# Kernel optimization log

Measured on AMD Instinct MI355X. Metric: run time of the kernel, lower is better.

Reference implementation:

```python
import math
import jax, jax.numpy as jnp
from jax import lax

D_MODEL = 1024
BATCH = 8
SEQ = 8192
DEPTH = 1

GRID_W = 64
CTX_LEN = 256
MIX_WIDTH = D_MODEL
SSM_WIDTH = MIX_WIDTH // 2
SSM_GROUP = 16
SSM_GROUPS = SSM_WIDTH // SSM_GROUP
SSM_STATE = 64
ATTN_WIDTH = MIX_WIDTH - SSM_WIDTH
DIFF_HEADS = 4
DIFF_HEAD_DIM = ATTN_WIDTH // (2 * DIFF_HEADS)
ROT_FREQS = DIFF_HEAD_DIM // 4
ROPE_BASE = 10000.0
IN_WIDTH = SSM_WIDTH + 3 * ATTN_WIDTH
D_FF = 128 * ((8 * D_MODEL // 3 + 127) // 128)
Q_BLOCK = 128
N_MOD = 9
EPS = 1e-6


def rms_norm(x, g):
    xf = x.astype(jnp.float32)
    y = xf * lax.rsqrt(jnp.mean(xf * xf, axis=-1, keepdims=True) + EPS)
    return (y * g.astype(jnp.float32)).astype(x.dtype)


def adaln(h, g, mod, i):
    return rms_norm(h, g) * (1.0 + mod[:, :, 3 * i + 1]) + mod[:, :, 3 * i]


def swiglu(h, w_in, w_out):
    gate, up = jnp.split(h @ w_in, 2, axis=-1)
    return (jax.nn.silu(gate) * up) @ w_out


def axial_rope_tables(rows):
    row = jnp.repeat(jnp.arange(rows, dtype=jnp.float32), GRID_W)
    col = jnp.tile(jnp.arange(GRID_W, dtype=jnp.float32), rows)
    inv_freq = ROPE_BASE ** (-jnp.arange(ROT_FREQS, dtype=jnp.float32) / ROT_FREQS)
    ang = jnp.stack([row[:, None] * inv_freq, col[:, None] * inv_freq], axis=1)
    return jnp.cos(ang), jnp.sin(ang)


def apply_axial_rope(t, cos, sin):
    ts = t.astype(jnp.float32).reshape(*t.shape[:-1], 2, 2, ROT_FREQS)
    x1 = ts[..., 0, :]
    x2 = ts[..., 1, :]
    cb = cos[None, :, None, None]
    sb = sin[None, :, None, None]
    out = jnp.stack([x1 * cb - x2 * sb, x2 * cb + x1 * sb], axis=-2)
    return out.reshape(t.shape).astype(t.dtype)


def cmul(ar, ai, br, bi):
    return ar * br - ai * bi, ar * bi + ai * br


def zoh_discretise(a_re, a_im, log_dt, b_re, b_im):
    dt = jnp.exp(log_dt)[:, None]
    mag = jnp.exp(dt * a_re)
    abar_re = mag * jnp.cos(dt * a_im)
    abar_im = mag * jnp.sin(dt * a_im)
    zr = abar_re - 1.0
    zi = abar_im
    den = a_re * a_re + a_im * a_im
    coef_re = (zr * a_re + zi * a_im) / den
    coef_im = (zi * a_re - zr * a_im) / den
    bbar_re, bbar_im = cmul(coef_re[..., None], coef_im[..., None], b_re, b_im)
    return abar_re, abar_im, bbar_re, bbar_im


def diag_scan(abar_re, abar_im, bu_re, bu_im, reverse):
    length = bu_re.shape[1]
    a_re = jnp.broadcast_to(abar_re, (1, length) + abar_re.shape)
    a_im = jnp.broadcast_to(abar_im, (1, length) + abar_im.shape)

    def combine(e1, e2):
        a1r, a1i, b1r, b1i = e1
        a2r, a2i, b2r, b2i = e2
        ar, ai = cmul(a2r, a2i, a1r, a1i)
        br, bi = cmul(a2r, a2i, b1r, b1i)
        return ar, ai, br + b2r, bi + b2i

    return lax.associative_scan(combine, (a_re, a_im, bu_re, bu_im), axis=1, reverse=reverse)


def s5_readout(h_re, h_im, c_re, c_im):
    return jnp.einsum('blgp,ghp->blgh', h_re, c_re) - jnp.einsum('blgp,ghp->blgh', h_im, c_im)


def s5_bidirectional(u_lat, u_ctx, a_re, a_im, log_dt, b_re, b_im, c_re, c_im, d_skip,
                     w_glu, b_glu, with_ctx_out):
    f32 = jnp.float32
    out_dtype = u_lat.dtype
    u_lat = u_lat.astype(f32)
    u_ctx = u_ctx.astype(f32)
    d_skip = d_skip.astype(f32)
    y_lat = d_skip * u_lat
    y_ctx = d_skip * u_ctx if with_ctx_out else None
    for direction in range(2):
        reverse = direction == 1
        abr, abi, bbr, bbi = zoh_discretise(a_re[direction].astype(f32), a_im[direction].astype(f32),
                                            log_dt[direction].astype(f32),
                                            b_re[direction].astype(f32), b_im[direction].astype(f32))
        cr = c_re[direction].astype(f32)
        ci = c_im[direction].astype(f32)
        buc_r = jnp.einsum('blgh,gph->blgp', u_ctx, bbr)
        buc_i = jnp.einsum('blgh,gph->blgp', u_ctx, bbi)
        _, _, hc_r, hc_i = diag_scan(abr, abi, buc_r, buc_i, reverse)
        end = 0 if reverse else -1
        h0_r = hc_r[:, end][:, None]
        h0_i = hc_i[:, end][:, None]
        bul_r = jnp.einsum('blgh,gph->blgp', u_lat, bbr)
        bul_i = jnp.einsum('blgh,gph->blgp', u_lat, bbi)
        ap_r, ap_i, hl_r, hl_i = diag_scan(abr, abi, bul_r, bul_i, reverse)
        carry_r, carry_i = cmul(ap_r, ap_i, h0_r, h0_i)
        y_lat = y_lat + s5_readout(hl_r + carry_r, hl_i + carry_i, cr, ci)
        if with_ctx_out:
            y_ctx = y_ctx + s5_readout(hc_r, hc_i, cr, ci)

    def glu(y):
        g = jax.nn.gelu(y).reshape(*y.shape[:2], SSM_WIDTH)
        return g * jax.nn.sigmoid(g @ w_glu.astype(f32) + b_glu.astype(f32))

    out_ctx = glu(y_ctx).astype(out_dtype) if with_ctx_out else None
    return glu(y_lat).astype(out_dtype), out_ctx


def diff_softmax_attend(q, k, v, lam):
    s = jnp.einsum('bqhcd,bkhcd->bhcqk', q, k).astype(jnp.float32) * (DIFF_HEAD_DIM ** -0.5)
    p = jax.nn.softmax(s, axis=-1)
    p_diff = p[:, :, 0] - lam * p[:, :, 1]
    return jnp.einsum('bhqk,bkhe->bqhe', p_diff.astype(v.dtype), v)


def differential_attention(q_lat, k_lat, v_lat, q_ctx, k_ctx, v_ctx, lam_q, lam_k, subln_g,
                           lam_init, with_ctx_out):
    f32 = jnp.float32
    lam = (jnp.exp(jnp.sum(lam_q[0].astype(f32) * lam_k[0].astype(f32)))
           - jnp.exp(jnp.sum(lam_q[1].astype(f32) * lam_k[1].astype(f32))) + lam_init)
    B, L = q_lat.shape[:2]
    k_all = jnp.concatenate([k_lat, k_ctx], axis=1)
    v_all = jnp.concatenate([v_lat, v_ctx], axis=1)
    nb = L // Q_BLOCK
    q_blocks = q_lat.reshape(B, nb, Q_BLOCK, DIFF_HEADS, 2, DIFF_HEAD_DIM).swapaxes(0, 1)
    o = lax.map(lambda qb: diff_softmax_attend(qb, k_all, v_all, lam), q_blocks)
    o_lat = o.swapaxes(0, 1).reshape(B, L, DIFF_HEADS, 2 * DIFF_HEAD_DIM)

    def finish(out):
        return (rms_norm(out, subln_g) * (1.0 - lam_init)).reshape(*out.shape[:2], ATTN_WIDTH)

    out_ctx = finish(diff_softmax_attend(q_ctx, k_ctx, v_ctx, lam)) if with_ctx_out else None
    return finish(o_lat), out_ctx


def split_mixer_inputs(p):
    b, n, _ = p.shape
    o1 = SSM_WIDTH
    o2 = o1 + ATTN_WIDTH
    o3 = o2 + ATTN_WIDTH
    u = p[..., :o1].reshape(b, n, SSM_GROUPS, SSM_GROUP)
    q = p[..., o1:o2].reshape(b, n, DIFF_HEADS, 2, DIFF_HEAD_DIM)
    k = p[..., o2:o3].reshape(b, n, DIFF_HEADS, 2, DIFF_HEAD_DIM)
    v = p[..., o3:].reshape(b, n, DIFF_HEADS, 2 * DIFF_HEAD_DIM)
    return u, q, k, v


def hybrid_mixer(h_lat, h_ctx, cos, sin, w_in, w_out, a_re, a_im, log_dt, b_re, b_im, c_re, c_im,
                 d_skip, w_glu, b_glu, lam_q, lam_k, subln_g, lam_init, with_ctx_out):
    u_lat, q_lat, k_lat, v_lat = split_mixer_inputs(h_lat @ w_in)
    u_ctx, q_ctx, k_ctx, v_ctx = split_mixer_inputs(h_ctx @ w_in)
    q_lat = apply_axial_rope(q_lat, cos, sin)
    k_lat = apply_axial_rope(k_lat, cos, sin)
    s_lat, s_ctx = s5_bidirectional(u_lat, u_ctx, a_re, a_im, log_dt, b_re, b_im, c_re, c_im,
                                    d_skip, w_glu, b_glu, with_ctx_out)
    a_lat, a_ctx = differential_attention(q_lat, k_lat, v_lat, q_ctx, k_ctx, v_ctx, lam_q, lam_k,
                                          subln_g, lam_init, with_ctx_out)
    y_lat = jnp.concatenate([s_lat, a_lat], axis=-1) @ w_out
    y_ctx = jnp.concatenate([s_ctx, a_ctx], axis=-1) @ w_out if with_ctx_out else None
    return y_lat, y_ctx


def setup_inputs(seed: int = 0) -> dict:
    key = jax.random.key(seed)
    ks = jax.random.split(key, 26)
    f32 = jnp.float32
    nrm = lambda k, shape, s: jax.random.normal(k, shape, f32) * s
    D, G, P, H = D_MODEL, SSM_GROUPS, SSM_STATE, SSM_GROUP
    a_im0 = math.pi * jnp.arange(P, dtype=f32)
    log_lo, log_hi = math.log(0.001), math.log(0.1)
    return {
        'x': nrm(ks[0], (BATCH, SEQ, D), 1.0),
        'c': nrm(ks[1], (BATCH, D), 1.0),
        'ctx': nrm(ks[2], (BATCH, CTX_LEN, D), 1.0),
        'c_ctx': nrm(ks[3], (D,), 1.0),
        'w_mod': nrm(ks[4], (DEPTH, D, N_MOD * D), 0.5 * D ** -0.5),
        'b_mod': nrm(ks[5], (DEPTH, N_MOD * D), 0.02),
        'norm_g': 1.0 + nrm(ks[6], (DEPTH, 3, D), 0.02),
        'ffn_w_in': nrm(ks[7], (DEPTH, 2, D, 2 * D_FF), D ** -0.5),
        'ffn_w_out': nrm(ks[8], (DEPTH, 2, D_FF, D), D_FF ** -0.5),
        'w_in': nrm(ks[9], (DEPTH, D, IN_WIDTH), D ** -0.5),
        'w_out': nrm(ks[10], (DEPTH, MIX_WIDTH, D), MIX_WIDTH ** -0.5),
        'ssm_a_re': -0.5 + nrm(ks[11], (DEPTH, 2, G, P), 0.01),
        'ssm_a_im': a_im0 + nrm(ks[12], (DEPTH, 2, G, P), 0.01),
        'ssm_log_dt': log_lo + (log_hi - log_lo) * jax.random.uniform(ks[13], (DEPTH, 2, G), f32),
        'ssm_b_re': nrm(ks[14], (DEPTH, 2, G, P, H), (2 * H) ** -0.5),
        'ssm_b_im': nrm(ks[15], (DEPTH, 2, G, P, H), (2 * H) ** -0.5),
        'ssm_c_re': nrm(ks[16], (DEPTH, 2, G, H, P), (2 * P) ** -0.5),
        'ssm_c_im': nrm(ks[17], (DEPTH, 2, G, H, P), (2 * P) ** -0.5),
        'ssm_d': nrm(ks[18], (DEPTH, G, H), 1.0),
        'w_glu': nrm(ks[19], (DEPTH, SSM_WIDTH, SSM_WIDTH), SSM_WIDTH ** -0.5),
        'b_glu': nrm(ks[20], (DEPTH, SSM_WIDTH), 0.02),
        'lam_q': nrm(ks[21], (DEPTH, 2, DIFF_HEAD_DIM), 0.1),
        'lam_k': nrm(ks[22], (DEPTH, 2, DIFF_HEAD_DIM), 0.1),
        'subln_g': 1.0 + nrm(ks[23], (DEPTH, 2 * DIFF_HEAD_DIM), 0.02),
        'final_g': 1.0 + nrm(ks[24], (D,), 0.02),
    }


def reference(x, c, ctx, c_ctx, w_mod, b_mod, norm_g, ffn_w_in, ffn_w_out, w_in, w_out,
              ssm_a_re, ssm_a_im, ssm_log_dt, ssm_b_re, ssm_b_im, ssm_c_re, ssm_c_im, ssm_d,
              w_glu, b_glu, lam_q, lam_k, subln_g, final_g):
    B, L, _ = x.shape
    rows = L // GRID_W
    cos, sin = axial_rope_tables(rows)
    silu_c = jax.nn.silu(c)
    silu_cc = jax.nn.silu(c_ctx)
    for l in range(DEPTH):
        update_ctx = l < DEPTH - 1
        lam_init = 0.8 - 0.6 * math.exp(-0.3 * l)
        mod_lat = (silu_c @ w_mod[l] + b_mod[l]).reshape(B, 1, N_MOD, D_MODEL)
        mod_ctx = (silu_cc @ w_mod[l] + b_mod[l]).reshape(1, 1, N_MOD, D_MODEL)
        x = x + 0.5 * mod_lat[:, :, 2] * swiglu(adaln(x, norm_g[l, 0], mod_lat, 0),
                                                ffn_w_in[l, 0], ffn_w_out[l, 0])
        ctx = ctx + 0.5 * mod_ctx[:, :, 2] * swiglu(adaln(ctx, norm_g[l, 0], mod_ctx, 0),
                                                    ffn_w_in[l, 0], ffn_w_out[l, 0])
        y_lat, y_ctx = hybrid_mixer(adaln(x, norm_g[l, 1], mod_lat, 1),
                                    adaln(ctx, norm_g[l, 1], mod_ctx, 1),
                                    cos, sin, w_in[l], w_out[l], ssm_a_re[l], ssm_a_im[l],
                                    ssm_log_dt[l], ssm_b_re[l], ssm_b_im[l], ssm_c_re[l],
                                    ssm_c_im[l], ssm_d[l], w_glu[l], b_glu[l], lam_q[l], lam_k[l],
                                    subln_g[l], lam_init, update_ctx)
# ... rest of the reference not shown
```

## Files before the change

### kernel.hip

```cpp
#include <hip/hip_runtime.h>
#include <hip/hip_cooperative_groups.h>
#include <cstdio>
#include <cstdint>
namespace cg = cooperative_groups;
namespace pg8 {
#define PG8_LAS __attribute__((address_space(3)))
typedef unsigned short bf16_t;
typedef short bf16x8 __attribute__((ext_vector_type(8)));
typedef float f32x4 __attribute__((ext_vector_type(4)));
typedef unsigned u32x4 __attribute__((ext_vector_type(4)));
constexpr int BM = 256, BK = 64, HALF = 128, HTB = HALF * BK * 2  , STAGE_BYTES = 8 * HTB, NXCD = 8, WGM = 8;

__host__ __device__ __forceinline__ int lds_byte(int r, int c) { const int st = (r >> 4) * 2 + (c >> 5), rr = r & 15, cc = c & 31, ob = rr * 64 + cc * 2; return st * 1024 + (ob ^ (((ob >> 9) & 1) << 5)); }
__host__ __device__ __forceinline__ void stage_rc(int b, int& R, int& C) { const int st = b / 1024, sb = b % 1024, swz = sb ^ (((sb >> 9) & 1) << 5); R = (st >> 1) * 16 + swz / 64; C = (st & 1) * 32 + (swz % 64) / 2; }
__host__ __device__ __forceinline__ int perm32(int rho) { const int n = rho >> 4, i = rho & 15; return 8 * (i >> 2) + 4 * n + (i & 3); }

struct Unit { int pm, pn; };
struct Gemm { const bf16_t* A; const bf16_t* Bt; int M, N, K; };

__device__ __forceinline__ unsigned cvt_pk_bf16(float lo, float hi) { unsigned r; asm volatile("v_cvt_pk_bf16_f32 %0, %1, %2" : "=v"(r) : "v"(lo), "v"(hi)); return r; }
typedef float f32x2 __attribute__((ext_vector_type(2)));
typedef unsigned u32x2 __attribute__((ext_vector_type(2)));
constexpr int ROWS_B = 8448, TILES_B = 33, NROWS = 8 * ROWS_B;

struct TileOrder {
    int nM, nN, nwg, G, c, lat;
    __device__ __forceinline__ void init(int nM_, int nN_, int G_, int c_, int lat_) { nM = nM_; nN = nN_; nwg = nM_ * nN_; G = G_; c = c_; lat = lat_; }
    __device__ __forceinline__ bool next(int i, Unit& u) const {
        const long L = (long)i * G + c; if (L >= nwg) return false;
        int wgid = (int)L; { const int q = nwg / NXCD, r = nwg % NXCD, xcd = wgid % NXCD, off = wgid / NXCD; wgid = (xcd < r ? xcd * (q + 1) : r * (q + 1) + (xcd - r) * q) + off; }
        const int nig = WGM * nN, gid = wgid / nig, fm = gid * WGM, gsz = (nM - fm) < WGM ? (nM - fm) : WGM;
        const int lm = fm + ((wgid % nig) % gsz); u.pn = (wgid % nig) / gsz; u.pm = lat ? (lm >> 5) * TILES_B + (lm & 31) : lm; return true;
    }
    __device__ __forceinline__ void a_ready(const Unit&) const {}
    __device__ __forceinline__ void done(const Unit&) const {}
};

__device__ __forceinline__ float fast_sigmoid(float z) { return __builtin_amdgcn_rcpf(1.0f + __builtin_amdgcn_exp2f(-1.4426950408889634f * z)); }
__device__ __forceinline__ float bf_lo(unsigned w) { return __uint_as_float(w << 16); }
__device__ __forceinline__ float bf_hi(unsigned w) { return __uint_as_float(w & 0xffff0000u); }

struct EpiSwiglu {
    static constexpr bool PERM = true, AFTER_DRAIN = false;
    bf16_t* O; int ldc; const float* rss; const float* bias;
    __device__ __forceinline__ void operator()(const f32x4 (&acc)[2][2][4][2], const Unit& u, int wr, int wc, int fr, int fq) const {
        const int row0 = u.pm * BM + wr * 64 + fr, col0 = u.pn * HALF + wc * 32 + 8 * fq;
        f32x4 bv[2][2];
#pragma unroll
        for (int bj = 0; bj < 2; ++bj)
#pragma unroll
            for (int n = 0; n < 2; ++n) bv[bj][n] = rss ? *(const f32x4*)(bias + (u.pm / TILES_B) * 5632 + u.pn * BM + bj * HALF + wc * 32 + 8 * fq + 4 * n) : (f32x4){0.f, 0.f, 0.f, 0.f};
#pragma unroll
        for (int ai = 0; ai < 2; ++ai)
#pragma unroll
            for (int m = 0; m < 4; ++m) {
                bf16_t* rowp = O + (size_t)(row0 + ai * HALF + m * 16) * ldc + col0;
                float v[8];
                const float rstd = rss ? 1.0f / sqrtf(rss[row0 + ai * HALF + m * 16] * (1.0f / 1024.0f) + 1e-6f) : 1.0f;
#pragma unroll
                for (int n = 0; n < 2; ++n)
#pragma unroll
                    for (int e = 0; e < 4; ++e) { const float gt = acc[ai][0][m][n][e] * rstd + bv[0][n][e], up = acc[ai][1][m][n][e] * rstd + bv[1][n][e]; v[4 * n + e] = gt * fast_sigmoid(gt) * up; }
                u32x4 w; w.x = cvt_pk_bf16(v[0], v[1]); w.y = cvt_pk_bf16(v[2], v[3]); w.z = cvt_pk_bf16(v[4], v[5]); w.w = cvt_pk_bf16(v[6], v[7]);
                *(u32x4*)rowp = w;
            }
    }
};

struct EpiResid {
    static constexpr bool PERM = true, AFTER_DRAIN = false;
    const float* res_lat; const float* res_ctx; float* out_lat; float* out_ctx; const float* mod; int modoff; float scale;
    __device__ __forceinline__ void operator()(const f32x4 (&acc)[2][2][4][2], const Unit& u, int wr, int wc, int fr, int fq) const {
        const int b = u.pm / TILES_B, jt = u.pm - b * TILES_B;
        const float* rb; float* ob; const float* gv;
        if (jt < 32) { const size_t o = ((size_t)b * 8192 + (size_t)jt * 256) * 1024; rb = res_lat + o; ob = out_lat + o; gv = mod + b * 9216 + modoff; }
        else { const size_t o = (size_t)b * 256 * 1024; rb = res_ctx + o; ob = out_ctx + o; gv = mod + 8 * 9216 + modoff; }
        const int rl = wr * 64 + fr, col0 = u.pn * BM + wc * 32 + 8 * fq;
        f32x4 g[2][2];
#pragma unroll
        for (int bj = 0; bj < 2; ++bj)
#pragma unroll
            for (int n = 0; n < 2; ++n) g[bj][n] = *(const f32x4*)(gv + col0 + bj * HALF + 4 * n) * scale;
#pragma unroll
        for (int ai = 0; ai < 2; ++ai)
#pragma unroll
            for (int m = 0; m < 4; ++m) { const size_t ro = (size_t)(rl + ai * HALF + m * 16) * 1024 + col0;
#pragma unroll
                for (int bj = 0; bj < 2; ++bj)
#pragma unroll
                    for (int n = 0; n < 2; ++n) { const size_t p = ro + bj * HALF + 4 * n; const f32x4 x = *(const f32x4*)(rb + p); *(f32x4*)(ob + p) = x + g[bj][n] * acc[ai][bj][m][n]; } }
    }
};

struct EpiResidNorm {
    static constexpr bool PERM = true, AFTER_DRAIN = false;
    const float* res_lat; const float* res_ctx; float* out_lat; float* out_ctx; const float* mod; int gateoff; int half_gate; const float* ng; int scaleoff; bf16_t* XNo; float* rss;
    __device__ __forceinline__ void operator()(const f32x4 (&acc)[2][2][4][2], const Unit& u, int wr, int wc, int fr, int fq) const {
        const int b = u.pm / TILES_B, jt = u.pm - b * TILES_B;
        const float* rb; float* ob; const float* mv;
        if (jt < 32) { const size_t o = ((size_t)b * 8192 + (size_t)jt * 256) * 1024; rb = res_lat + o; ob = out_lat + o; mv = mod + b * 9216; }
        else { const size_t o = (size_t)b * 256 * 1024; rb = res_ctx + o; ob = out_ctx + o; mv = mod + 8 * 9216; }
        const int rl = wr * 64 + fr, col0 = u.pn * BM + wc * 32 + 8 * fq;
        const float scale = half_gate ? 0.5f : 1.0f;
        float q[2][4];
#pragma unroll
        for (int ai = 0; ai < 2; ++ai)
#pragma unroll
            for (int m = 0; m < 4; ++m) q[ai][m] = 0.f;
#pragma unroll
        for (int bj = 0; bj < 2; ++bj) {
            const int c = col0 + bj * HALF;
            const f32x4 g0 = *(const f32x4*)(mv + gateoff + c) * scale, g1 = *(const f32x4*)(mv + gateoff + c + 4) * scale;
            const f32x4 gs0 = *(const f32x4*)(ng + c) * (*(const f32x4*)(mv + scaleoff + c) + 1.0f), gs1 = *(const f32x4*)(ng + c + 4) * (*(const f32x4*)(mv + scaleoff + c + 4) + 1.0f);
#pragma unroll
            for (int ai = 0; ai < 2; ++ai)
#pragma unroll
                for (int m = 0; m < 4; ++m) { const int rr = rl + ai * HALF + m * 16; const size_t p = (size_t)rr * 1024 + c; const size_t prow = (size_t)u.pm * BM + rr;
                    const f32x4 y0 = *(const f32x4*)(rb + p) + g0 * acc[ai][bj][m][0], y1 = *(const f32x4*)(rb + p + 4) + g1 * acc[ai][bj][m][1];
                    *(f32x4*)(ob + p) = y0; *(f32x4*)(ob + p + 4) = y1;
                    q[ai][m] += (y0[0] * y0[0] + y0[1] * y0[1]) + (y0[2] * y0[2] + y0[3] * y0[3]) + (y1[0] * y1[0] + y1[1] * y1[1]) + (y1[2] * y1[2] + y1[3] * y1[3]);
                    const f32x4 z0 = y0 * gs0, z1 = y1 * gs1;
                    u32x4 w; w.x = cvt_pk_bf16(z0[0], z0[1]); w.y = cvt_pk_bf16(z0[2], z0[3]); w.z = cvt_pk_bf16(z1[0], z1[1]); w.w = cvt_pk_bf16(z1[2], z1[3]);
                    *(u32x4*)(XNo + prow * 1024 + c) = w;
                    if (m & 1) asm volatile("" ::: "memory"); }
        }
#pragma unroll
        for (int ai = 0; ai < 2; ++ai)
#pragma unroll
            for (int m = 0; m < 4; ++m) { float t = q[ai][m]; t += __shfl_xor(t, 16); t += __shfl_xor(t, 32);
                if (fq == 0) __hip_atomic_fetch_add((__attribute__((address_space(1))) float*)(rss + (size_t)u.pm * BM + rl + ai * HALF + m * 16), t, __ATOMIC_RELAXED, __HIP_MEMORY_SCOPE_AGENT); }
    }
};

struct EpiInproj {
    static constexpr bool PERM = true, AFTER_DRAIN = false;
    bf16_t* U; bf16_t* Q; bf16_t* K; bf16_t* V; const float* rope; const float* rss; const float* bias;
    __device__ __forceinline__ void operator()(const f32x4 (&acc)[2][2][4][2], const Unit& u, int wr, int wc, int fr, int fq) const {
        const int sec = u.pn >> 1, jt = u.pm % TILES_B;
        bf16_t* base = sec == 0 ? U : sec == 1 ? Q : sec == 2 ? K : V;
        const bool dorope = (sec == 1 || sec == 2) && jt < 32;
        const float qs = sec == 1 ? 0.125f * 1.4426950408889634f : 1.0f;
        const int col0 = (u.pn & 1) * BM + wc * 32 + 8 * fq, axis = wc & 1;
        const float* bp = bias + (jt < 32 ? u.pm / TILES_B : 8) * 2048 + u.pn * BM + wc * 32 + 8 * fq;
        f32x4 bv[2][2];
#pragma unroll
        for (int bj = 0; bj < 2; ++bj)
#pragma unroll
            for (int n = 0; n < 2; ++n) bv[bj][n] = *(const f32x4*)(bp + bj * HALF + 4 * n);
#pragma unroll
        for (int ai = 0; ai < 2; ++ai)
#pragma unroll
            for (int m = 0; m < 4; ++m) {
                const int rowl = wr * 64 + fr + ai * HALF + m * 16;
                bf16_t* rowp = base + (size_t)(u.pm * BM + rowl) * 512 + col0;
                const float rstd = 1.0f / sqrtf(rss[u.pm * BM + rowl] * (1.0f / 1024.0f) + 1e-6f);
                f32x4 cs0 = {1.f, 0.f, 1.f, 0.f}, cs1 = {1.f, 0.f, 1.f, 0.f};
                if (dorope) { const int t = jt * 256 + rowl, pos = axis ? (t & 63) : (t >> 6); const float* rp = rope + (pos * 16 + 4 * fq) * 2; cs0 = *(const f32x4*)rp; cs1 = *(const f32x4*)(rp + 4); }
#pragma unroll
                for (int bj = 0; bj < 2; ++bj) {
                    const f32x4 a0 = acc[ai][bj][m][0] * rstd + bv[bj][0], a1 = acc[ai][bj][m][1] * rstd + bv[bj][1];
                    float o[8];
                    o[0] = a0[0] * cs0[0] - a0[1] * cs0[1]; o[1] = a0[1] * cs0[0] + a0[0] * cs0[1];
                    o[2] = a0[2] * cs0[2] - a0[3] * cs0[3]; o[3] = a0[3] * cs0[2] + a0[2] * cs0[3];
                    o[4] = a1[0] * cs1[0] - a1[1] * cs1[1]; o[5] = a1[1] * cs1[0] + a1[0] * cs1[1];
                    o[6] = a1[2] * cs1[2] - a1[3] * cs1[3]; o[7] = a1[3] * cs1[2] + a1[2] * cs1[3];
                    u32x4 w; w.x = cvt_pk_bf16(o[0] * qs, o[1] * qs); w.y = cvt_pk_bf16(o[2] * qs, o[3] * qs); w.z = cvt_pk_bf16(o[4] * qs, o[5] * qs); w.w = cvt_pk_bf16(o[6] * qs, o[7] * qs);
                    *(u32x4*)(rowp + bj * HALF) = w;
                }
            }
    }
};

struct EpiGlu {
    static constexpr bool PERM = true, AFTER_DRAIN = false;
    const bf16_t* Gb; const float* bglu; bf16_t* SA;
    __device__ __forceinline__ void operator()(const f32x4 (&acc)[2][2][4][2], const Unit& u, int wr, int wc, int fr, int fq) const {
        const int row0 = u.pm * BM + wr * 64 + fr, col0 = u.pn * BM + wc * 32 + 8 * fq;
        f32x4 bv[2][2];
#pragma unroll
        for (int bj = 0; bj < 2; ++bj)
#pragma unroll
            for (int n = 0; n < 2; ++n) bv[bj][n] = *(const f32x4*)(bglu + col0 + bj * HALF + 4 * n);
#pragma unroll
        for (int ai = 0; ai < 2; ++ai)
#pragma unroll
            for (int m = 0; m < 4; ++m) { const size_t row = (size_t)(row0 + ai * HALF + m * 16);
#pragma unroll
                for (int bj = 0; bj < 2; ++bj) {
                    const u32x4 gw = *(const u32x4*)(Gb + row * 512 + col0 + bj * HALF);
                    const f32x4 z0 = acc[ai][bj][m][0] + bv[bj][0], z1 = acc[ai][bj][m][1] + bv[bj][1];
                    u32x4 w;
                    w.x = cvt_pk_bf16(bf_lo(gw.x) * fast_sigmoid(z0[0]), bf_hi(gw.x) * fast_sigmoid(z0[1]));
                    w.y = cvt_pk_bf16(bf_lo(gw.y) * fast_sigmoid(z0[2]), bf_hi(gw.y) * fast_sigmoid(z0[3]));
                    w.z = cvt_pk_bf16(bf_lo(gw.z) * fast_sigmoid(z1[0]), bf_hi(gw.z) * fast_sigmoid(z1[1]));
                    w.w = cvt_pk_bf16(bf_lo(gw.w) * fast_sigmoid(z1[2]), bf_hi(gw.w) * fast_sigmoid(z1[3]));
                    *(u32x4*)(SA + row * 1024 + col0 + bj * HALF) = w;
                } }
    }
};

template <class Epi, class Sched, bool ALIGN_EPI = false, bool SP2 = false>
__device__ __forceinline__ void gemm_phase(PG8_LAS unsigned char* lds, const Gemm g, const Sched& S, const Epi& E) {
    int tid_ = threadIdx.x; asm volatile("" : "+v"(tid_));
    const int tid = tid_, wid = __builtin_amdgcn_readfirstlane(tid >> 6), lane = tid & 63, wr = wid >> 2, wc = wid & 3, fr = lane & 15, fq = lane >> 4;
    const int K = g.K, nt = K / BK;
    unsigned voffA[2], voffB[2];
#pragma unroll
    for (int i = 0; i < 2; ++i) { int R, C; stage_rc(tid * 16 + i * 8192, R, C); const int Rb = Epi::PERM ? ((R & ~31) + perm32(R & 31)) : R;
        voffA[i] = (unsigned)(R * K + C) * 2u; voffB[i] = (unsigned)(Rb * K + C) * 2u; }
    const size_t kstep = (size_t)(BK * 2);
    const size_t hstep = (size_t)HALF * K * 2;
    const size_t tstep = 2 * hstep;
    const unsigned ldsw = (unsigned)wid * 1024u;
// ... 117 lines not shown
constexpr int SHM_V = KVBLK * 128 * 2, SHM_K = KVBLK * 64 * 2, SHM_ATTN = 2 * SHM_V + 2 * SHM_K + NW * 64 * 4;
#define KSWZ64(row, colB) ((row) * 128 + ((colB) ^ ((((row) >> 1) & 7) << 4)))
#define SBAR() __builtin_amdgcn_sched_barrier(0)
__device__ __forceinline__ int crow(int r, int hi) { return (r & 3) + 8 * (r >> 2) + 4 * hi; }
__device__ __forceinline__ unsigned cvtpk(float lo, float hi) { unsigned r; asm volatile("v_cvt_pk_bf16_f32 %0, %1, %2" : "=v"(r) : "v"(lo), "v"(hi)); return r; }
constexpr float THR2 = 11.5f;
template <bool FIRST, bool GUARD>
__device__ __forceinline__ void partialSM(f32x16& p0, f32x16& p1, float& m_reg, float& alpha) {
  if (!GUARD) {
    alpha = 1.f;
#pragma unroll
    for (int r = 0; r < 16; ++r) p0[r] = __builtin_amdgcn_exp2f(p0[r]);
    return;
  }
  if (!FIRST) { if (__builtin_expect(__any(m_reg != 0.f), 0)) {
#pragma unroll
      for (int r = 0; r < 16; ++r) { p0[r] -= m_reg; p1[r] -= m_reg; } } }
  float a = fmaxf(fmaxf(p0[0], p0[1]), p1[0]), b = fmaxf(fmaxf(p0[2], p0[3]), p1[1]); a = fmaxf(fmaxf(a, p1[2]), p1[3]);
#pragma unroll
  for (int r = 4; r < 16; r += 4) { a = fmaxf(fmaxf(a, p0[r]), p0[r + 1]); b = fmaxf(fmaxf(b, p0[r + 2]), p0[r + 3]); a = fmaxf(fmaxf(a, p1[r]), p1[r + 1]); b = fmaxf(fmaxf(b, p1[r + 2]), p1[r + 3]); }
  float pmax = fmaxf(a, b);
  { auto rr = __builtin_amdgcn_permlane32_swap(__float_as_uint(pmax), __float_as_uint(pmax), false, false);
    pmax = fmaxf(__uint_as_float(rr[0]), __uint_as_float(rr[1])); }
  alpha = 1.f;
  if (FIRST) {
    if (__builtin_expect(__any(fabsf(pmax) > THR2), 0)) { const float dl = fabsf(pmax) > THR2 ? pmax : 0.f; m_reg = dl;
#pragma unroll
      for (int r = 0; r < 16; ++r) { p0[r] -= dl; p1[r] -= dl; } }
  } else {
    if (__builtin_expect(__any(pmax > THR2), 0)) { const float dl = fmaxf(pmax, 0.f); m_reg += dl;
#pragma unroll
      for (int r = 0; r < 16; ++r) { p0[r] -= dl; p1[r] -= dl; }
      alpha = __builtin_amdgcn_exp2f(-dl); }
  }
#pragma unroll
  for (int r = 0; r < 16; ++r) p0[r] = __builtin_amdgcn_exp2f(p0[r]);
}
__device__ __forceinline__ void finishSM(f32x16& p0, f32x16& p1, bf16x8& pa0, bf16x8& pa1, bf16x8& pa2, bf16x8& pa3) {
#pragma unroll
  for (int r = 0; r < 16; ++r) p1[r] = __builtin_amdgcn_exp2f(p1[r]);
#define PK4(P, BASE, OUT) do { u32x4 w = {cvtpk(P[BASE + 0], P[BASE + 1]), cvtpk(P[BASE + 2], P[BASE + 3]), cvtpk(P[BASE + 4], P[BASE + 5]), cvtpk(P[BASE + 6], P[BASE + 7])}; \
    OUT = *reinterpret_cast<bf16x8*>(&w); } while (0)
  PK4(p0, 0, pa0); PK4(p0, 8, pa1); PK4(p1, 0, pa2); PK4(p1, 8, pa3);
#undef PK4
}
__device__ __forceinline__ void qkt(f32x16& p0, f32x16& p1, const char* Ks, const bf16x8* qr, int r32, int hi) {
  p0 = f32x16{}; p1 = f32x16{};
#pragma unroll
  for (int d0 = 0; d0 < 4; ++d0) { const int cb = (d0 * 16 + hi * 8) * 2;
    bf16x8 b0 = *reinterpret_cast<const bf16x8*>(Ks + KSWZ64(r32, cb));
    bf16x8 b1 = *reinterpret_cast<const bf16x8*>(Ks + KSWZ64(32 + r32, cb));
    p0 = __builtin_amdgcn_mfma_f32_32x32x16_bf16(b0, qr[d0], p0, 0, 0, 0);
    p1 = __builtin_amdgcn_mfma_f32_32x32x16_bf16(b1, qr[d0], p1, 0, 0, 0); }
}
__device__ __forceinline__ int v_st(int k, int c) { const int kk = k; return ((kk >> 3) * 4 + (c >> 5)) * 512 + ((kk & 7) * 32 + (c & 31)) * 2; }
__device__ __forceinline__ int v_rd_base(int lane) { return ((lane & 3) << 3) | (((lane >> 2) & 3) << 6) | (((lane >> 4) & 1) << 5) | (((lane >> 5) & 1) << 8); }
constexpr int v_rd_off(int d0, int ks, int half) { return d0 * 512 + ks * 4096 + half * 2048; }
template <int OFF> __device__ __forceinline__ s16x4 tr_read(int vb) {
  s16x4 r; asm volatile("ds_read_b64_tr_b16 %0, %1 offset:%2" : "=&v"(r) : "v"(vb), "i"(OFF) : "memory"); return r;
}
template <int D0> __device__ __forceinline__ void pv_one(f32x16& od, int vb, bf16x8 pa0, bf16x8 pa1, bf16x8 pa2, bf16x8 pa3) {
  const s16x4 l0 = tr_read<v_rd_off(D0, 0, 0)>(vb), h0 = tr_read<v_rd_off(D0, 0, 1)>(vb), l1 = tr_read<v_rd_off(D0, 1, 0)>(vb), h1 = tr_read<v_rd_off(D0, 1, 1)>(vb);
  const s16x4 l2 = tr_read<v_rd_off(D0, 2, 0)>(vb), h2 = tr_read<v_rd_off(D0, 2, 1)>(vb), l3 = tr_read<v_rd_off(D0, 3, 0)>(vb), h3 = tr_read<v_rd_off(D0, 3, 1)>(vb);
  asm volatile("s_waitcnt lgkmcnt(0)" ::: "memory"); SBAR();
#define PK(L, H) (bf16x8){L[0], L[1], L[2], L[3], H[0], H[1], H[2], H[3]}
  od = __builtin_amdgcn_mfma_f32_32x32x16_bf16(pa0, PK(l0, h0), od, 0, 0, 0);
  od = __builtin_amdgcn_mfma_f32_32x32x16_bf16(pa1, PK(l1, h1), od, 0, 0, 0);
  od = __builtin_amdgcn_mfma_f32_32x32x16_bf16(pa2, PK(l2, h2), od, 0, 0, 0);
  od = __builtin_amdgcn_mfma_f32_32x32x16_bf16(pa3, PK(l3, h3), od, 0, 0, 0);
#undef PK
}
__device__ __forceinline__ void pv_d0(f32x16* o, f32x16& osum, int vb, bf16x8 pa0, bf16x8 pa1, bf16x8 pa2, bf16x8 pa3) {
  { const bf16x8 ones = {16256, 16256, 16256, 16256, 16256, 16256, 16256, 16256};
    osum = __builtin_amdgcn_mfma_f32_32x32x16_bf16(pa0, ones, osum, 0, 0, 0); osum = __builtin_amdgcn_mfma_f32_32x32x16_bf16(pa1, ones, osum, 0, 0, 0);
    osum = __builtin_amdgcn_mfma_f32_32x32x16_bf16(pa2, ones, osum, 0, 0, 0); osum = __builtin_amdgcn_mfma_f32_32x32x16_bf16(pa3, ones, osum, 0, 0, 0); }
  pv_one<0>(o[0], vb, pa0, pa1, pa2, pa3); pv_one<1>(o[1], vb, pa0, pa1, pa2, pa3); pv_one<2>(o[2], vb, pa0, pa1, pa2, pa3); pv_one<3>(o[3], vb, pa0, pa1, pa2, pa3);
}
#define TRSET(L, D0) do { L[0] = tr_read<v_rd_off(D0, 0, 0)>(vb); L[1] = tr_read<v_rd_off(D0, 0, 1)>(vb); L[2] = tr_read<v_rd_off(D0, 1, 0)>(vb); L[3] = tr_read<v_rd_off(D0, 1, 1)>(vb); \
    L[4] = tr_read<v_rd_off(D0, 2, 0)>(vb); L[5] = tr_read<v_rd_off(D0, 2, 1)>(vb); L[6] = tr_read<v_rd_off(D0, 3, 0)>(vb); L[7] = tr_read<v_rd_off(D0, 3, 1)>(vb); } while (0)
#define PKV(L, k) (bf16x8){L[2 * (k)][0], L[2 * (k)][1], L[2 * (k)][2], L[2 * (k)][3], L[2 * (k) + 1][0], L[2 * (k) + 1][1], L[2 * (k) + 1][2], L[2 * (k) + 1][3]}
#define MM4(OD, L) do { OD = __builtin_amdgcn_mfma_f32_32x32x16_bf16(pa0, PKV(L, 0), OD, 0, 0, 0); OD = __builtin_amdgcn_mfma_f32_32x32x16_bf16(pa1, PKV(L, 1), OD, 0, 0, 0); \
    OD = __builtin_amdgcn_mfma_f32_32x32x16_bf16(pa2, PKV(L, 2), OD, 0, 0, 0); OD = __builtin_amdgcn_mfma_f32_32x32x16_bf16(pa3, PKV(L, 3), OD, 0, 0, 0); } while (0)
#define LWAIT() do { asm volatile("s_waitcnt lgkmcnt(0)" ::: "memory"); SBAR(); } while (0)
__device__ __forceinline__ void pv_d0_pipe(f32x16* o, f32x16& osum, int vb, bf16x8 pa0, bf16x8 pa1, bf16x8 pa2, bf16x8 pa3) {
  s16x4 LA[8], LB[8];
  __builtin_amdgcn_s_setprio(1);
  TRSET(LA, 0); SBAR();
  { const bf16x8 ones = {16256, 16256, 16256, 16256, 16256, 16256, 16256, 16256};
    osum = __builtin_amdgcn_mfma_f32_32x32x16_bf16(pa0, ones, osum, 0, 0, 0); osum = __builtin_amdgcn_mfma_f32_32x32x16_bf16(pa1, ones, osum, 0, 0, 0);
    osum = __builtin_amdgcn_mfma_f32_32x32x16_bf16(pa2, ones, osum, 0, 0, 0); osum = __builtin_amdgcn_mfma_f32_32x32x16_bf16(pa3, ones, osum, 0, 0, 0); }
  LWAIT(); TRSET(LB, 1); SBAR(); MM4(o[0], LA); SBAR();
  LWAIT(); TRSET(LA, 2); SBAR(); MM4(o[1], LB); SBAR();
  LWAIT(); TRSET(LB, 3); SBAR(); MM4(o[2], LA); SBAR();
  LWAIT(); MM4(o[3], LB);
}
#undef TRSET
#undef PKV
#undef MM4
#undef LWAIT
template <int COMP, bool GUARD>
__device__ __forceinline__ bool body(const bf16_t* __restrict__ Qb, const bf16_t* __restrict__ Kh, const bf16_t* __restrict__ Vh, float* Ob, bf16_t* __restrict__ SAo, float lam, const float* __restrict__ sg, int seq, char* lds) {
  int tid_ = threadIdx.x; asm volatile("" : "+v"(tid_));
  const int tid = tid_, wid = tid >> 6, lane = tid & 63, r32 = lane & 31, hi = lane >> 5;
  char* V_lds = lds; char* K_lds = lds + 4 * SHM_V;
  float* ws = (float*)(lds + 4 * SHM_V + 4 * SHM_K) + wid * 64; float* al_l = ws + 32;
  float m_reg = 0.f; f32x16 o[4] = {}; f32x16 osum = {}; bf16x8 qr[4];
  const bf16_t* Qw = Qb + (long)(wid * QBLK + r32) * LDQ + hi * 8;
#pragma unroll
  for (int d0 = 0; d0 < 4; ++d0) qr[d0] = *reinterpret_cast<const bf16x8*>(Qw + d0 * 16);
  const int sr = tid >> 4, sc = (tid & 15) * 8, vst0 = v_st(sr, sc), vst1 = v_st(32 + sr, sc);
  const int ksr = tid >> 3, ksc = (tid & 7) * 8, kst = KSWZ64(ksr, ksc * 2);
  const int vb0 = (int)(uintptr_t)V_lds + v_rd_base(lane);
  bf16x8 rvs0, rvs1, rks0;
#define SLOAD(k0) do { rvs0 = *reinterpret_cast<const bf16x8*>(&Vh[(long)((k0) + sr) * LDV + sc]); rvs1 = *reinterpret_cast<const bf16x8*>(&Vh[(long)((k0) + 32 + sr) * LDV + sc]); \
    rks0 = *reinterpret_cast<const bf16x8*>(&Kh[(long)((k0) + ksr) * LDK + ksc]); } while (0)
#define SWRITE(slot) do { *(bf16x8*)(V_lds + (slot) * SHM_V + vst0) = rvs0; *(bf16x8*)(V_lds + (slot) * SHM_V + vst1) = rvs1; *(bf16x8*)(K_lds + (slot) * SHM_K + kst) = rks0; } while (0)
#define RESC(a) do { if (__any((a) < 1.f)) { if (hi == 0) al_l[r32] = (a); asm volatile("s_waitcnt lgkmcnt(0)" ::: "memory"); \
    _Pragma("unroll") for (int r = 0; r < 16; ++r) { const float f_ = al_l[crow(r, hi)]; osum[r] *= f_; _Pragma("unroll") for (int d = 0; d < 4; ++d) o[d][r] *= f_; } } } while (0)
  f32x16 pA0, pA1, pB0, pB1; float alA, alB; bf16x8 pa0, pa1, pa2, pa3; const int NT = seq / KVBLK;
  SLOAD(0); SWRITE(0); SLOAD(KVBLK); __syncthreads();
  qkt(pA0, pA1, K_lds, qr, r32, hi); partialSM<true, GUARD>(pA0, pA1, m_reg, alA);
  SWRITE(1); SLOAD(2 * KVBLK); __syncthreads();
  const int grp = __builtin_amdgcn_readfirstlane(wid >> 2);
#define ITER(X0, X1, Y0, Y1, alX, i) do { const int scur = (i) & 3, sp = ((i) - 1) & 3, sn = ((i) + 1) & 3; \
    SBAR(); qkt(X0, X1, K_lds + scur * SHM_K, qr, r32, hi); \
    finishSM(Y0, Y1, pa0, pa1, pa2, pa3); SBAR(); \
    if (grp) { SWRITE(sn); if ((i) + 2 < NT) SLOAD(((i) + 2) * KVBLK); __syncthreads(); } \
    if (GUARD) pv_d0(o, osum, vb0 + sp * SHM_V, pa0, pa1, pa2, pa3); else pv_d0_pipe(o, osum, vb0 + sp * SHM_V, pa0, pa1, pa2, pa3); partialSM<false, GUARD>(X0, X1, m_reg, alX); if (!GUARD) __builtin_amdgcn_s_setprio(0); \
    if (GUARD) RESC(alX); \
    if (!grp) { SWRITE(sn); if ((i) + 2 < NT) SLOAD(((i) + 2) * KVBLK); __syncthreads(); } } while (0)
  int i = 1;
  for (; i + 1 < NT; i += 2) {
    ITER(pB0, pB1, pA0, pA1, alB, i);
    ITER(pA0, pA1, pB0, pB1, alA, i + 1);
  }
  { const int scur = i & 3, sp = (i - 1) & 3;
  SBAR(); qkt(pB0, pB1, K_lds + scur * SHM_K, qr, r32, hi);
  finishSM(pA0, pA1, pa0, pa1, pa2, pa3); SBAR();
  pv_d0(o, osum, vb0 + sp * SHM_V, pa0, pa1, pa2, pa3); partialSM<false, GUARD>(pB0, pB1, m_reg, alB);
  if (GUARD) RESC(alB);
  finishSM(pB0, pB1, pa0, pa1, pa2, pa3); SBAR();
  pv_d0(o, osum, vb0 + scur * SHM_V, pa0, pa1, pa2, pa3); }
#undef ITER
  if (!GUARD) {
    bool ok = true;
#pragma unroll
    for (int r = 0; r < 16; ++r) ok = ok && (osum[r] > 0.f) && (osum[r] < 3.0e38f);
    if (__syncthreads_or(ok ? 0 : 1)) return true;
  }
  float rli[16];
#pragma unroll
  for (int r = 0; r < 16; ++r) rli[r] = __builtin_amdgcn_rcpf(osum[r]);
  float* Ow = Ob + (long)(wid * QBLK) * LDO;
  if (COMP == 0) {
#pragma unroll
    for (int r = 0; r < 16; ++r) { const int orow = crow(r, hi);
#pragma unroll
      for (int d0 = 0; d0 < 4; ++d0) Ow[(long)orow * LDO + d0 * 32 + r32] = o[d0][r] * rli[r]; }
  } else {
    float ss[16];
#pragma unroll
    for (int r = 0; r < 16; ++r) { const int orow = crow(r, hi); float q = 0.f;
#pragma unroll
      for (int d0 = 0; d0 < 4; ++d0) { const float d = Ow[(long)orow * LDO + d0 * 32 + r32] - lam * (o[d0][r] * rli[r]); o[d0][r] = d; q = fmaf(d, d, q); }
      ss[r] = q; }
#pragma unroll
    for (int r = 0; r < 16; ++r) { float q = ss[r]; q += __shfl_xor(q, 1); q += __shfl_xor(q, 2); q += __shfl_xor(q, 4); q += __shfl_xor(q, 8); q += __shfl_xor(q, 16);
      ss[r] = 1.0f / sqrtf(q * (1.0f / 128.0f) + 1e-6f); }
    float gsub[4];
#pragma unroll
    for (int d0 = 0; d0 < 4; ++d0) gsub[d0] = sg[d0 * 32 + r32] * 0.8f;
    bf16_t* Sw = SAo + (long)(wid * QBLK) * 1024;
#pragma unroll
    for (int r = 0; r < 16; ++r) { const int orow = crow(r, hi);
#pragma unroll
      for (int d0 = 0; d0 < 4; ++d0) { const float y = o[d0][r] * ss[r] * gsub[d0]; unsigned u = __builtin_bit_cast(unsigned, y); u = (u + 0x7fffu + ((u >> 16) & 1u)) >> 16;
        Sw[(long)orow * 1024 + d0 * 32 + r32] = (bf16_t)u; } }
  }
  asm volatile("s_waitcnt vmcnt(0) lgkmcnt(0)" ::: "memory"); __syncthreads();
  return false;
#undef SLOAD
#undef SWRITE
#undef RESC
}
#undef SBAR
}

#define GAS __attribute__((address_space(1)))
#define LAS __attribute__((address_space(3)))
typedef unsigned short bf16;
typedef unsigned v4u __attribute__((ext_vector_type(4)));
typedef float f32x4 __attribute__((ext_vector_type(4)));
typedef float f32x16 __attribute__((ext_vector_type(16)));
typedef short bf16x8 __attribute__((ext_vector_type(8)));

constexpr int NWAVES = 8, NTHR = 512;
constexpr int DM = 1024, DFF = 2816, NB = 8, SEQ = 8192, CTXL = 256, NMODV = 9 * DM;
constexpr int ROWS_B = 8448, TILES_B = 33, NROWS = NB * ROWS_B;

constexpr size_t MiB = 1u << 20;
constexpr size_t WS_CTL = 0, CTL_ZERO_BYTES = 1 * MiB;
constexpr size_t WS_MOD = 4096;
constexpr size_t WS_BIAS1 = 352 * 1024, WS_BIAS2 = 640 * 1024;
constexpr size_t WS_RSS1 = 69 * MiB, WS_RSS2 = 69 * MiB + 512 * 1024;
constexpr size_t WS_BAR = 512 * 1024, BAR_ZERO_BYTES = 16384;
constexpr size_t WS_ABAR = 1 * MiB, WS_APOW = WS_ABAR + 32768, WS_BBT = WS_APOW + 32768, WS_CM = WS_BBT + 262144, WS_ROPE = WS_CM + 262144;
constexpr size_t WS_W1A = 2 * MiB, WS_W1B = 13 * MiB, WS_W2A = 19 * MiB, WS_W2B = 30 * MiB, WS_WIN = 36 * MiB, WS_WOUT = 40 * MiB, WS_WGLU = 42 * MiB;
constexpr size_t WS_E = 43 * MiB, WS_HIN = 52 * MiB, WS_XC = 61 * MiB;
constexpr size_t WS_XN = 70 * MiB;
constexpr size_t WS_ACT = 202 * MiB;
constexpr size_t WS_OATT = WS_ACT, WS_G = WS_ACT + 264 * MiB;
// ... 606 lines not shown
```

Before: 5.441 ms.

## Batch residual epilogue loads and interleave softmax exp2 with PV MFMAs

The residual and residual+norm GEMM epilogues now issue a batch of residual-row loads before any arithmetic or stores, and use 32-bit byte offsets. This exposes more memory-level parallelism. In the norm epilogue, the per-row sum-of-squares shuffle and atomic now happen inside the row loop. In the unguarded attention path, the exp2 of the next score tile is spread between the PV MFMA groups instead of running in a separate partial-softmax pass, and the rescale factor is fixed at 1. This relies on the unguarded path's later validity check, and it risks numerical differences if the scores were not already max-shifted.

```diff
diff --git a/kernel.hip b/kernel.hip
--- a/kernel.hip
+++ b/kernel.hip
@@ -76,19 +76,23 @@
         if (jt < 32) { const size_t o = ((size_t)b * 8192 + (size_t)jt * 256) * 1024; rb = res_lat + o; ob = out_lat + o; gv = mod + b * 9216 + modoff; }
         else { const size_t o = (size_t)b * 256 * 1024; rb = res_ctx + o; ob = out_ctx + o; gv = mod + 8 * 9216 + modoff; }
         const int rl = wr * 64 + fr, col0 = u.pn * BM + wc * 32 + 8 * fq;
-        f32x4 g[2][2];
-#pragma unroll
-        for (int bj = 0; bj < 2; ++bj)
-#pragma unroll
-            for (int n = 0; n < 2; ++n) g[bj][n] = *(const f32x4*)(gv + col0 + bj * HALF + 4 * n) * scale;
-#pragma unroll
-        for (int ai = 0; ai < 2; ++ai)
-#pragma unroll
-            for (int m = 0; m < 4; ++m) { const size_t ro = (size_t)(rl + ai * HALF + m * 16) * 1024 + col0;
-#pragma unroll
-                for (int bj = 0; bj < 2; ++bj)
-#pragma unroll
-                    for (int n = 0; n < 2; ++n) { const size_t p = ro + bj * HALF + 4 * n; const f32x4 x = *(const f32x4*)(rb + p); *(f32x4*)(ob + p) = x + g[bj][n] * acc[ai][bj][m][n]; } }
+        const char* rbb = (const char*)rb; char* obb = (char*)ob;
+#pragma unroll
+        for (int bj = 0; bj < 2; ++bj) {
+            const int c = col0 + bj * HALF;
+            const f32x4 g0 = *(const f32x4*)(gv + c) * scale, g1 = *(const f32x4*)(gv + c + 4) * scale;
+#pragma unroll
+            for (int kb = 0; kb < 8; kb += 8) {
+                f32x4 x0[8], x1[8];
+#pragma unroll
+                for (int k = 0; k < 8; ++k) { const int ai = (kb + k) >> 2, m = (kb + k) & 3; const unsigned pb = (unsigned)((rl + ai * HALF + m * 16) * 1024 + c) * 4u; x0[k] = *(const f32x4*)(rbb + pb); x1[k] = *(const f32x4*)(rbb + pb + 16); }
+                asm volatile("" ::: "memory");
+#pragma unroll
+                for (int k = 0; k < 8; ++k) { const int ai = (kb + k) >> 2, m = (kb + k) & 3; const unsigned pb = (unsigned)((rl + ai * HALF + m * 16) * 1024 + c) * 4u;
+                    *(f32x4*)(obb + pb) = x0[k] + g0 * acc[ai][bj][m][0]; *(f32x4*)(obb + pb + 16) = x1[k] + g1 * acc[ai][bj][m][1]; }
+                asm volatile("" ::: "memory");
+            }
+        }
     }
 };
 
@@ -102,33 +106,35 @@
         else { const size_t o = (size_t)b * 256 * 1024; rb = res_ctx + o; ob = out_ctx + o; mv = mod + 8 * 9216; }
         const int rl = wr * 64 + fr, col0 = u.pn * BM + wc * 32 + 8 * fq;
         const float scale = half_gate ? 0.5f : 1.0f;
-        float q[2][4];
-#pragma unroll
-        for (int ai = 0; ai < 2; ++ai)
-#pragma unroll
-            for (int m = 0; m < 4; ++m) q[ai][m] = 0.f;
+#ifndef EPI_RB
+#define EPI_RB 4
+#endif
+        const char* rbb = (const char*)rb; char* obb = (char*)ob;
+        typedef __attribute__((address_space(1))) float gfloat_t;
 #pragma unroll
         for (int bj = 0; bj < 2; ++bj) {
             const int c = col0 + bj * HALF;
             const f32x4 g0 = *(const f32x4*)(mv + gateoff + c) * scale, g1 = *(const f32x4*)(mv + gateoff + c + 4) * scale;
             const f32x4 gs0 = *(const f32x4*)(ng + c) * (*(const f32x4*)(mv + scaleoff + c) + 1.0f), gs1 = *(const f32x4*)(ng + c + 4) * (*(const f32x4*)(mv + scaleoff + c + 4) + 1.0f);
 #pragma unroll
-            for (int ai = 0; ai < 2; ++ai)
-#pragma unroll
-                for (int m = 0; m < 4; ++m) { const int rr = rl + ai * HALF + m * 16; const size_t p = (size_t)rr * 1024 + c; const size_t prow = (size_t)u.pm * BM + rr;
-                    const f32x4 y0 = *(const f32x4*)(rb + p) + g0 * acc[ai][bj][m][0], y1 = *(const f32x4*)(rb + p + 4) + g1 * acc[ai][bj][m][1];
-                    *(f32x4*)(ob + p) = y0; *(f32x4*)(ob + p + 4) = y1;
-                    q[ai][m] += (y0[0] * y0[0] + y0[1] * y0[1]) + (y0[2] * y0[2] + y0[3] * y0[3]) + (y1[0] * y1[0] + y1[1] * y1[1]) + (y1[2] * y1[2] + y1[3] * y1[3]);
+            for (int kb = 0; kb < 8; kb += EPI_RB) {
+                f32x4 x0[EPI_RB], x1[EPI_RB];
+#pragma unroll
+                for (int k = 0; k < EPI_RB; ++k) { const int ai = (kb + k) >> 2, m = (kb + k) & 3; const unsigned pb = (unsigned)((rl + ai * HALF + m * 16) * 1024 + c) * 4u; x0[k] = *(const f32x4*)(rbb + pb); x1[k] = *(const f32x4*)(rbb + pb + 16); }
+                asm volatile("" ::: "memory");
+#pragma unroll
+                for (int k = 0; k < EPI_RB; ++k) { const int ai = (kb + k) >> 2, m = (kb + k) & 3; const int rr = rl + ai * HALF + m * 16; const unsigned pb = (unsigned)(rr * 1024 + c) * 4u; const size_t prow = (size_t)u.pm * BM + rr;
+                    const f32x4 y0 = x0[k] + g0 * acc[ai][bj][m][0], y1 = x1[k] + g1 * acc[ai][bj][m][1];
+                    *(f32x4*)(obb + pb) = y0; *(f32x4*)(obb + pb + 16) = y1;
+                    float t = (y0[0] * y0[0] + y0[1] * y0[1]) + (y0[2] * y0[2] + y0[3] * y0[3]) + (y1[0] * y1[0] + y1[1] * y1[1]) + (y1[2] * y1[2] + y1[3] * y1[3]);
                     const f32x4 z0 = y0 * gs0, z1 = y1 * gs1;
                     u32x4 w; w.x = cvt_pk_bf16(z0[0], z0[1]); w.y = cvt_pk_bf16(z0[2], z0[3]); w.z = cvt_pk_bf16(z1[0], z1[1]); w.w = cvt_pk_bf16(z1[2], z1[3]);
                     *(u32x4*)(XNo + prow * 1024 + c) = w;
-                    if (m & 1) asm volatile("" ::: "memory"); }
-        }
-#pragma unroll
-        for (int ai = 0; ai < 2; ++ai)
-#pragma unroll
-            for (int m = 0; m < 4; ++m) { float t = q[ai][m]; t += __shfl_xor(t, 16); t += __shfl_xor(t, 32);
-                if (fq == 0) __hip_atomic_fetch_add((__attribute__((address_space(1))) float*)(rss + (size_t)u.pm * BM + rl + ai * HALF + m * 16), t, __ATOMIC_RELAXED, __HIP_MEMORY_SCOPE_AGENT); }
+                    t += __shfl_xor(t, 16); t += __shfl_xor(t, 32);
+                    if (fq == 0) __hip_atomic_fetch_add((gfloat_t*)(rss + prow), t, __ATOMIC_RELAXED, __HIP_MEMORY_SCOPE_AGENT); }
+                asm volatile("" ::: "memory");
+            }
+        }
     }
 };
 
@@ -412,17 +418,19 @@
 #define MM4(OD, L) do { OD = __builtin_amdgcn_mfma_f32_32x32x16_bf16(pa0, PKV(L, 0), OD, 0, 0, 0); OD = __builtin_amdgcn_mfma_f32_32x32x16_bf16(pa1, PKV(L, 1), OD, 0, 0, 0); \
     OD = __builtin_amdgcn_mfma_f32_32x32x16_bf16(pa2, PKV(L, 2), OD, 0, 0, 0); OD = __builtin_amdgcn_mfma_f32_32x32x16_bf16(pa3, PKV(L, 3), OD, 0, 0, 0); } while (0)
 #define LWAIT() do { asm volatile("s_waitcnt lgkmcnt(0)" ::: "memory"); SBAR(); } while (0)
-__device__ __forceinline__ void pv_d0_pipe(f32x16* o, f32x16& osum, int vb, bf16x8 pa0, bf16x8 pa1, bf16x8 pa2, bf16x8 pa3) {
+__device__ __forceinline__ void pv_d0_pipe(f32x16* o, f32x16& osum, int vb, bf16x8 pa0, bf16x8 pa1, bf16x8 pa2, bf16x8 pa3, f32x16& px) {
   s16x4 LA[8], LB[8];
   __builtin_amdgcn_s_setprio(1);
   TRSET(LA, 0); SBAR();
   { const bf16x8 ones = {16256, 16256, 16256, 16256, 16256, 16256, 16256, 16256};
     osum = __builtin_amdgcn_mfma_f32_32x32x16_bf16(pa0, ones, osum, 0, 0, 0); osum = __builtin_amdgcn_mfma_f32_32x32x16_bf16(pa1, ones, osum, 0, 0, 0);
     osum = __builtin_amdgcn_mfma_f32_32x32x16_bf16(pa2, ones, osum, 0, 0, 0); osum = __builtin_amdgcn_mfma_f32_32x32x16_bf16(pa3, ones, osum, 0, 0, 0); }
-  LWAIT(); TRSET(LB, 1); SBAR(); MM4(o[0], LA); SBAR();
-  LWAIT(); TRSET(LA, 2); SBAR(); MM4(o[1], LB); SBAR();
-  LWAIT(); TRSET(LB, 3); SBAR(); MM4(o[2], LA); SBAR();
-  LWAIT(); MM4(o[3], LB);
+#define EX4(B) do { px[B] = __builtin_amdgcn_exp2f(px[B]); px[B + 1] = __builtin_amdgcn_exp2f(px[B + 1]); px[B + 2] = __builtin_amdgcn_exp2f(px[B + 2]); px[B + 3] = __builtin_amdgcn_exp2f(px[B + 3]); } while (0)
+  LWAIT(); TRSET(LB, 1); SBAR(); MM4(o[0], LA); EX4(0); SBAR();
+  LWAIT(); TRSET(LA, 2); SBAR(); MM4(o[1], LB); EX4(4); SBAR();
+  LWAIT(); TRSET(LB, 3); SBAR(); MM4(o[2], LA); EX4(8); SBAR();
+  LWAIT(); MM4(o[3], LB); EX4(12);
+#undef EX4
 }
 #undef TRSET
 #undef PKV
@@ -456,7 +464,7 @@
     SBAR(); qkt(X0, X1, K_lds + scur * SHM_K, qr, r32, hi); \
     finishSM(Y0, Y1, pa0, pa1, pa2, pa3); SBAR(); \
     if (grp) { SWRITE(sn); if ((i) + 2 < NT) SLOAD(((i) + 2) * KVBLK); __syncthreads(); } \
-    if (GUARD) pv_d0(o, osum, vb0 + sp * SHM_V, pa0, pa1, pa2, pa3); else pv_d0_pipe(o, osum, vb0 + sp * SHM_V, pa0, pa1, pa2, pa3); partialSM<false, GUARD>(X0, X1, m_reg, alX); if (!GUARD) __builtin_amdgcn_s_setprio(0); \
+    if (GUARD) pv_d0(o, osum, vb0 + sp * SHM_V, pa0, pa1, pa2, pa3); else pv_d0_pipe(o, osum, vb0 + sp * SHM_V, pa0, pa1, pa2, pa3, X0); if (GUARD) partialSM<false, GUARD>(X0, X1, m_reg, alX); else { alX = 1.f; __builtin_amdgcn_s_setprio(0); } \
     if (GUARD) RESC(alX); \
     if (!grp) { SWRITE(sn); if ((i) + 2 < NT) SLOAD(((i) + 2) * KVBLK); __syncthreads(); } } while (0)
   int i = 1;
```

Result: no change. 5.420 ms (-0.4%).
